# Kernel optimization log

Hardware: AMD Instinct MI355X
Metric: run time of the kernel (lower is better)

Reference implementation:

```python
import jax
import jax.numpy as jnp
from jax import lax

D_MODEL = 1024
BATCH = 16
SEQ = 256
DEPTH = 4
DEC_BATCH = 4
DEC_SEQ = 1024
PAST_LEN = 256

GRID_W = 64
N_MIXERS = 3
N_MLA_LAYERS = (DEPTH + 2) // 3
N_GMLP_LAYERS = (DEPTH + 1) // 3
N_SWA_LAYERS = DEPTH // 3
ALPHA = (2.0 * DEPTH) ** 0.25
BETA = (8.0 * DEPTH) ** -0.25
MLA_HEADS = 8
MLA_Q_LORA = 384
MLA_KV_LORA = 256
MLA_NOPE = 128
MLA_ROPE = 64
MLA_V = 128
GM_FF = 6 * D_MODEL
GM_HALF = GM_FF // 2
GM_GROUPS = 8
CHUNK = 128
SWA_HEADS = 16
SWA_KV_HEADS = 4
SWA_HEAD_DIM = 64
WINDOW = 128
BAND = 128
N_EXPERTS = 16
EXPERT_FF = 2 * D_MODEL
EC_CAPACITY = 2
Q_BLOCK = 128
ROPE_BASE = 10000.0
NEG_INF = -1e30
EPS = 1e-6
F32 = jnp.float32


def rms_norm(x, gain):
    x32 = x.astype(F32)
    y = x32 * lax.rsqrt(jnp.mean(x32 * x32, axis=-1, keepdims=True) + EPS)
    return y.astype(x.dtype) * gain


def layer_norm(x, gain, bias=None):
    x32 = x.astype(F32)
    mu = jnp.mean(x32, axis=-1, keepdims=True)
    var = jnp.mean(jnp.square(x32 - mu), axis=-1, keepdims=True)
    y = ((x32 - mu) * lax.rsqrt(var + EPS)).astype(x.dtype) * gain
    return y if bias is None else y + bias


def modulation(cond, w, b):
    m = jax.nn.silu(cond) @ w + b
    return jnp.split(m[:, None, :], 6, axis=-1)


def axial_rope(x):
    L, d = x.shape[1], x.shape[-1]
    rows = L // GRID_W
    t_row = jnp.repeat(jnp.arange(rows), GRID_W).astype(F32)
    t_col = jnp.tile(jnp.arange(GRID_W), rows).astype(F32)
    n_freq = d // 4
    inv_freq = ROPE_BASE ** (-jnp.arange(n_freq, dtype=F32) / n_freq)

    def rot(xa, t):
        ang = t[:, None] * inv_freq[None, :]
        cos = jnp.cos(ang)[None, :, None, :]
        sin = jnp.sin(ang)[None, :, None, :]
        x1, x2 = jnp.split(xa, 2, axis=-1)
        return jnp.concatenate([x1 * cos - x2 * sin, x2 * cos + x1 * sin], axis=-1)

    xr, xc = jnp.split(x.astype(F32), 2, axis=-1)
    return jnp.concatenate([rot(xr, t_row), rot(xc, t_col)], axis=-1).astype(x.dtype)


def dense_attn(q, k, v, scale, sink=None):
    B, Lq, Hk, G, dk = q.shape
    nq = Lq // Q_BLOCK
    qb = jnp.moveaxis(q.reshape(B, nq, Q_BLOCK, Hk, G, dk), 1, 0)

    def one_block(qi):
        s = jnp.einsum('bqhgd,bkhd->bhgqk', qi, k).astype(F32) * scale
        if sink is not None:
            sk = jnp.broadcast_to(sink.astype(F32)[None, :, :, None, None], s.shape[:-1] + (1,))
            p = jax.nn.softmax(jnp.concatenate([s, sk], axis=-1), axis=-1)[..., :-1]
        else:
            p = jax.nn.softmax(s, axis=-1)
        return jnp.einsum('bhgqk,bkhd->bqhgd', p.astype(v.dtype), v)

    o = lax.map(one_block, qb)
    return jnp.moveaxis(o, 0, 1).reshape(B, Lq, Hk * G * v.shape[-1])


def window_attn(q, k, v, k_ctx, v_ctx, sink, scale):
    B, L, Hk, G, d = q.shape
    Lc = k_ctx.shape[1]
    nb = L // BAND
    qb = q.reshape(B, nb, BAND, Hk, G, d)

    def band(t):
        tp = jnp.pad(t, ((0, 0), (BAND, BAND), (0, 0), (0, 0))).reshape(B, nb + 2, BAND, Hk, t.shape[-1])
        return jnp.concatenate([tp[:, :-2], tp[:, 1:-1], tp[:, 2:]], axis=2)

    kb, vb = band(k), band(v)
    qi = jnp.arange(BAND)[:, None]
    kj = jnp.arange(3 * BAND)[None, :]
    rel = kj - BAND - qi
    kpos = jnp.arange(nb)[:, None, None] * BAND + kj[None] - BAND
    valid = (jnp.abs(rel) <= WINDOW)[None] & (kpos >= 0) & (kpos < L)

    s_loc = jnp.einsum('bnqhgd,bnkhd->bnhgqk', qb, kb).astype(F32) * scale
    s_loc = jnp.where(valid[None, :, None, None], s_loc, NEG_INF)
    s_ctx = jnp.einsum('bnqhgd,bchd->bnhgqc', qb, k_ctx).astype(F32) * scale
    s_sink = jnp.broadcast_to(sink.astype(F32)[None, None, :, :, None, None], s_loc.shape[:-1] + (1,))
    p = jax.nn.softmax(jnp.concatenate([s_loc, s_ctx, s_sink], axis=-1), axis=-1)
    p_loc = p[..., :3 * BAND].astype(v.dtype)
    p_ctx = p[..., 3 * BAND:3 * BAND + Lc].astype(v.dtype)
    o = (jnp.einsum('bnhgqk,bnkhd->bnqhgd', p_loc, vb)
         + jnp.einsum('bnhgqc,bchd->bnqhgd', p_ctx, v_ctx))
    return o.reshape(B, L, Hk * G * d)


def mla_project(h, w_in, q_gain, kv_gain, w_q_up):
    z = h @ w_in
    c_q, c_kv, k_pe = jnp.split(z, [MLA_Q_LORA, MLA_Q_LORA + MLA_KV_LORA], axis=-1)
    q = jnp.einsum('blr,rhd->blhd', rms_norm(c_q, q_gain), w_q_up)
    return q, rms_norm(c_kv, kv_gain), k_pe


def mla_keys_values(c_kv, k_pe, w_kv_up):
    kv = jnp.einsum('blr,rhd->blhd', c_kv, w_kv_up)
    k_nope, v = jnp.split(kv, [MLA_NOPE], axis=-1)
    k_rope = jnp.broadcast_to(k_pe[:, :, None, :], k_nope.shape[:3] + (MLA_ROPE,))
    return jnp.concatenate([k_nope, k_rope], axis=-1), v


def mla_context(h, w_in, q_gain, kv_gain, w_q_up, w_kv_up, w_out):
    q, c_kv, k_pe = mla_project(h, w_in, q_gain, kv_gain, w_q_up)
    k, v = mla_keys_values(c_kv, k_pe, w_kv_up)
    o = dense_attn(q[:, :, :, None, :], k, v, (MLA_NOPE + MLA_ROPE) ** -0.5)
    return o @ w_out, c_kv, k_pe


def mla_latent(h, ckv_ctx, kpe_ctx, w_in, q_gain, kv_gain, w_q_up, w_kv_up, w_out):
    q, c_kv, k_pe = mla_project(h, w_in, q_gain, kv_gain, w_q_up)
    q = jnp.concatenate([q[..., :MLA_NOPE], axial_rope(q[..., MLA_NOPE:])], axis=-1)
    k_pe = axial_rope(k_pe[:, :, None, :])[:, :, 0, :]
    k_lat, v_lat = mla_keys_values(c_kv, k_pe, w_kv_up)
    k_ctx, v_ctx = mla_keys_values(ckv_ctx, kpe_ctx, w_kv_up)
    k = jnp.concatenate([k_ctx, k_lat], axis=1)
    v = jnp.concatenate([v_ctx, v_lat], axis=1)
    o = dense_attn(q[:, :, :, None, :], k, v, (MLA_NOPE + MLA_ROPE) ** -0.5)
    return o @ w_out


def gmlp(h, w_in, v_gain, w_s, b_s, w_out):
    B, L, _ = h.shape
    z = jax.nn.gelu(h @ w_in)
    u, v = jnp.split(z, 2, axis=-1)
    v = layer_norm(v, v_gain)
    nc = L // CHUNK
    v = v.reshape(B, nc, CHUNK, GM_GROUPS, GM_HALF // GM_GROUPS)
    mixed = jnp.einsum('gnm,bkmgc->bkngc', w_s, v) + b_s.T[None, None, :, :, None]
    return (u * mixed.reshape(B, L, GM_HALF)) @ w_out


def swa_project(h, w_qkv):
    B, L, _ = h.shape
    qkv = h @ w_qkv
    q, k, v = jnp.split(qkv, [SWA_HEADS * SWA_HEAD_DIM, (SWA_HEADS + SWA_KV_HEADS) * SWA_HEAD_DIM], axis=-1)
    return (q.reshape(B, L, SWA_HEADS, SWA_HEAD_DIM),
            k.reshape(B, L, SWA_KV_HEADS, SWA_HEAD_DIM),
            v.reshape(B, L, SWA_KV_HEADS, SWA_HEAD_DIM))


def swa_context(h, w_qkv, sink, w_out):
    B, L, _ = h.shape
    q, k, v = swa_project(h, w_qkv)
    G = SWA_HEADS // SWA_KV_HEADS
    o = dense_attn(q.reshape(B, L, SWA_KV_HEADS, G, SWA_HEAD_DIM), k, v,
                   SWA_HEAD_DIM ** -0.5, sink.reshape(SWA_KV_HEADS, G))
    return o @ w_out, k, v


def swa_latent(h, k_ctx, v_ctx, w_qkv, sink, w_out):
    B, L, _ = h.shape
    q, k, v = swa_project(h, w_qkv)
    q, k = axial_rope(q), axial_rope(k)
    G = SWA_HEADS // SWA_KV_HEADS
    o = window_attn(q.reshape(B, L, SWA_KV_HEADS, G, SWA_HEAD_DIM), k, v, k_ctx, v_ctx,
                    sink.reshape(SWA_KV_HEADS, G), SWA_HEAD_DIM ** -0.5)
    return o @ w_out


def ec_moe(h, router, w_gate, w_up, w_down):
    x = h.reshape(-1, h.shape[-1])
    n_tok = x.shape[0]
    cap = EC_CAPACITY * n_tok // N_EXPERTS
    aff = jax.nn.softmax((x @ router).astype(F32), axis=-1)
    gate, idx = lax.top_k(aff.T, cap)
    xe = x[idx]
    hid = jax.nn.silu(jnp.einsum('ecd,edf->ecf', xe, w_gate)) * jnp.einsum('ecd,edf->ecf', xe, w_up)
    ye = jnp.einsum('ecf,efd->ecd', hid, w_down) * gate[..., None].astype(x.dtype)
    out = jnp.zeros_like(x).at[idx.reshape(-1)].add(ye.reshape(-1, x.shape[-1]))
    return out.reshape(h.shape)


def setup_inputs(seed: int = 0) -> dict:
    key = jax.random.key(seed)
    keys = jax.random.split(key, 40)
    counter = iter(range(40))

    def nrm(shape, scale=1.0):
        return jax.random.normal(keys[next(counter)], shape, F32) * scale

    d = D_MODEL
    return {
        'x_prompt': nrm((BATCH, SEQ, d)),
        'x_sample': nrm((DEC_BATCH, DEC_SEQ, d)),
        'cache_mla_ckv': nrm((DEC_BATCH, N_MLA_LAYERS, PAST_LEN, MLA_KV_LORA)),
        'cache_mla_kpe': nrm((DEC_BATCH, N_MLA_LAYERS, PAST_LEN, MLA_ROPE)),
        'cache_swa_k': nrm((DEC_BATCH, N_SWA_LAYERS, PAST_LEN, SWA_KV_HEADS, SWA_HEAD_DIM)),
        'cache_swa_v': nrm((DEC_BATCH, N_SWA_LAYERS, PAST_LEN, SWA_KV_HEADS, SWA_HEAD_DIM)),
        'c': nrm((DEC_BATCH, d)),
        'c_ctx': nrm((d,)),
        'mod_w': nrm((DEPTH, d, 6 * d), 0.5 * d ** -0.5),
        'mod_b': nrm((DEPTH, 6 * d), 0.02),
        'ln_gain': 1.0 + nrm((DEPTH, 2, d), 0.02),
        'ln_bias': nrm((DEPTH, 2, d), 0.02),
        'mla_w_in': nrm((N_MLA_LAYERS, d, MLA_Q_LORA + MLA_KV_LORA + MLA_ROPE), d ** -0.5),
        'mla_q_gain': 1.0 + nrm((N_MLA_LAYERS, MLA_Q_LORA), 0.02),
        'mla_kv_gain': 1.0 + nrm((N_MLA_LAYERS, MLA_KV_LORA), 0.02),
        'mla_w_q_up': nrm((N_MLA_LAYERS, MLA_Q_LORA, MLA_HEADS, MLA_NOPE + MLA_ROPE), MLA_Q_LORA ** -0.5),
        'mla_w_kv_up': nrm((N_MLA_LAYERS, MLA_KV_LORA, MLA_HEADS, MLA_NOPE + MLA_V), MLA_KV_LORA ** -0.5),
        'mla_w_out': nrm((N_MLA_LAYERS, MLA_HEADS * MLA_V, d), BETA * (MLA_HEADS * MLA_V) ** -0.5),
        'gm_w_in': nrm((N_GMLP_LAYERS, d, GM_FF), d ** -0.5),
        'gm_v_gain': 1.0 + nrm((N_GMLP_LAYERS, GM_HALF), 0.02),
        'gm_w_s': nrm((N_GMLP_LAYERS, GM_GROUPS, CHUNK, CHUNK), 0.5 * CHUNK ** -0.5),
        'gm_b_s': 1.0 + nrm((N_GMLP_LAYERS, GM_GROUPS, CHUNK), 0.1),
        'gm_w_out': nrm((N_GMLP_LAYERS, GM_HALF, d), BETA * GM_HALF ** -0.5),
        'swa_w_qkv': nrm((N_SWA_LAYERS, d, (SWA_HEADS + 2 * SWA_KV_HEADS) * SWA_HEAD_DIM), d ** -0.5),
        'swa_sink': nrm((N_SWA_LAYERS, SWA_HEADS), 0.5),
# ... rest of the reference not shown
```

## Files before the change

### kernel.hip

```cpp
#include <hip/hip_runtime.h>
#include <stdint.h>
#include <stdio.h>

#ifndef N_LAUNCH_PER_PHASE
#define N_LAUNCH_PER_PHASE 0
#endif

#define DEVI __device__ __forceinline__
#define LAS __attribute__((address_space(3)))
typedef unsigned short bf16_t;
typedef short bf16x8 __attribute__((ext_vector_type(8)));
typedef float f32x4 __attribute__((ext_vector_type(4)));
typedef float f32x2 __attribute__((ext_vector_type(2)));
typedef unsigned u32x4 __attribute__((ext_vector_type(4)));
typedef unsigned u32x2 __attribute__((ext_vector_type(2)));
typedef LAS unsigned char lds_t;

constexpr int D = 1024;
constexpr int NTOK = 8192, NPR = 4096;
constexpr int NROWS_KV = 9216;
constexpr int DEPTH = 4;
constexpr float ALPHA_F = 1.681792830507429f;
constexpr float EPS_F = 1e-6f;
constexpr float LOG2E = 1.4426950408889634f;
// ... 389 lines not shown
        if (t + 1 < nk) asm volatile("s_waitcnt vmcnt(6)" ::: "memory");
        else asm volatile("s_waitcnt vmcnt(0)" ::: "memory");
        asm volatile("s_waitcnt lgkmcnt(0)" ::: "memory");
        __builtin_amdgcn_s_barrier();
        asm volatile("" ::: "memory");
        if (t + 2 < nk) { xd.issue(t + 2, s2, tid); wd.issue(t + 2, s2 + BM * 128, tid); }
        gemm_compute<BM, TRANS>(s0, s0 + BM * 128, acc, wr, wc, lane);
        lds_t* tmp = s0; s0 = s1; s1 = s2; s2 = tmp;
    }
    __syncthreads();
    { int t2 = tid; asm volatile("" : "+v"(t2));
      const int w2 = t2 >> 6; epi(acc, w2 >> 2, w2 & 3, t2 & 63); }
}

DEVI int swz32(int row) { return ((((row >> 2) ^ (row >> 3)) & 1) << 1) | ((row >> 2) & 1); }
template <int BM> struct XDma32 {
    static constexpr int NI = BM / 128;
    const bf16_t* base; unsigned off[NI];
    template <class RowFn> DEVI void init(const RowFn& rowfn, int tid) {
        const int w = tid >> 6, i = tid & 63;
        base = rowfn.base;
#pragma unroll
        for (int j = 0; j < NI; ++j) { const int row = 128 * j + 16 * w + (i >> 2); off[j] = rowfn.offset(row) + (((i & 3) ^ swz32(row)) << 3); }
    }
    DEVI void issue(int kt32, lds_t* img, int tid) const {
        lds_t* dst = img + (tid >> 6) * 1024 + (tid & 63) * 16;
#pragma unroll
        for (int j = 0; j < NI; ++j) __builtin_amdgcn_global_load_lds((const unsigned*)(base + off[j] + kt32 * 32), (LAS unsigned*)(dst + j * 8192), 16, 0, 0);
    }
};
template <int BM, bool TRANS>
DEVI void gemm_compute32(lds_t* ximg, lds_t* wimg, f32x4 (&acc)[BM / 32][4], int wr, int wc, int lane) {
    constexpr int TM = BM / 32;
    const int r16 = lane & 15, g = lane >> 4;
    const int c0 = (g ^ swz32(r16)) << 4;
    lds_t* xb = ximg + (wr * (BM / 2) + r16) * 64 + c0;
    lds_t* wb = wimg + (wc * 64 + r16) * 64 + c0;
    bf16x8 wf[4], xf[TM];
#pragma unroll
    for (int nb = 0; nb < 4; ++nb) wf[nb] = lds_ld128(wb + nb * 1024);
#pragma unroll
    for (int mb = 0; mb < TM; ++mb) xf[mb] = lds_ld128(xb + mb * 1024);
#pragma unroll
    for (int mb = 0; mb < TM; ++mb)
#pragma unroll
        for (int nb = 0; nb < 4; ++nb)
            acc[mb][nb] = TRANS ? __builtin_amdgcn_mfma_f32_16x16x32_bf16(wf[nb], xf[mb], acc[mb][nb], 0, 0, 0)
                                : __builtin_amdgcn_mfma_f32_16x16x32_bf16(xf[mb], wf[nb], acc[mb][nb], 0, 0, 0);
}
template <int BM, bool TRANS, class RowFn, class WRowFn, class Epi>
DEVI void gemm_unit_bb4(lds_t* lds, const RowFn& rowfn, const WRowFn& wrowfn, int nk2  , const Epi& epi, int tid_in) {
    int tid = tid_in; asm volatile("" : "+v"(tid));
    constexpr int TM = BM / 32;
    constexpr int XB = BM * 64, STAGE = XB + 256 * 64;
    static_assert(BM == 256, "the counted waits below assume 2 + 2 DMA instructions per sub-tile");
    const int lane = tid & 63, wave = tid >> 6, wr = wave >> 2, wc = wave & 3;
    XDma32<BM> xd; XDma32<256> wd;
    xd.init(rowfn, tid); wd.init(wrowfn, tid);
    f32x4 acc[TM][4];
#pragma unroll
    for (int i = 0; i < TM; ++i)
#pragma unroll
        for (int j = 0; j < 4; ++j) acc[i][j] = (f32x4){0.f, 0.f, 0.f, 0.f};
    __syncthreads();
#pragma unroll
    for (int t = 0; t < 3; ++t) if (t < nk2) { xd.issue(t, lds + t * STAGE, tid); wd.issue(t, lds + t * STAGE + XB, tid); }
    for (int t = 0; t < nk2; ++t) {
        const int rem = nk2 - 1 - t;
        if (rem >= 2) asm volatile("s_waitcnt vmcnt(8)" ::: "memory");
        else if (rem == 1) asm volatile("s_waitcnt vmcnt(4)" ::: "memory");
        else asm volatile("s_waitcnt vmcnt(0)" ::: "memory");
        asm volatile("s_waitcnt lgkmcnt(0)" ::: "memory");
        __builtin_amdgcn_s_barrier();
        asm volatile("" ::: "memory");
        if (t + 3 < nk2) { lds_t* st = lds + ((t + 3) & 3) * STAGE; xd.issue(t + 3, st, tid); wd.issue(t + 3, st + XB, tid); }
        lds_t* cur = lds + (t & 3) * STAGE;
        gemm_compute32<BM, TRANS>(cur, cur + XB, acc, wr, wc, lane);
    }
    __syncthreads();
    { int t2 = tid; asm volatile("" : "+v"(t2));
      const int w2 = t2 >> 6; epi(acc, w2 >> 2, w2 & 3, t2 & 63); }
}

DEVI void phase_modulation(const Params& p, lds_t* lds, int bid, int nblk, int tid) {
    LAS float* sc = (LAS float*)lds;
    LAS float* red = (LAS float*)(lds + 20480);
    __syncthreads();
    for (int i = tid; i < 5 * 1024; i += NTHREADS) {
        const int cnd = i >> 10, k = i & 1023;
        const float v = cnd == 0 ? p.c_ctx[k] : p.c[(cnd - 1) * 1024 + k];
        sc[i] = silu_f(v);
    }
    __syncthreads();
    const int cg = tid & 31, kg = tid >> 5;
    for (int u = bid; u < DEPTH * 48; u += nblk) {
        const int l = u / 48, n0 = (u % 48) * 128;
        const float* w = p.mod_w + (size_t)l * 1024 * 6144 + n0 + 4 * cg;
        f32x4 a[5];
#pragma unroll
        for (int c = 0; c < 5; ++c) a[c] = (f32x4){0.f, 0.f, 0.f, 0.f};
#pragma unroll 8
        for (int kk = 0; kk < 64; ++kk) {
            const int k = kg * 64 + kk;
            const f32x4 wv = *(const f32x4*)(w + (size_t)k * 6144);
#pragma unroll
            for (int c = 0; c < 5; ++c) a[c] += wv * sc[c * 1024 + k];
        }
#pragma unroll
        for (int c = 0; c < 5; ++c) *(LAS f32x4*)(red + (kg * 5 + c) * 128 + 4 * cg) = a[c];
        __syncthreads();
        for (int i = tid; i < 5 * 128; i += NTHREADS) {
            const int c = i >> 7, n = i & 127;
            float s = 0.f;
#pragma unroll
            for (int q = 0; q < 16; ++q) s += red[(q * 5 + c) * 128 + n];
            p.mod[(size_t)(l * 5 + c) * 6144 + n0 + n] = s + p.mod_b[l * 6144 + n0 + n];
        }
        __syncthreads();
    }
}


DEVI void wconv_tile(const float* W, bf16_t* Wt, int K, int N, int tk, int tn, lds_t* lds, int tid) {
    LAS bf16_t* s = (LAS bf16_t*)lds;
    __syncthreads();
#pragma unroll
    for (int i = 0; i < 2; ++i) {
        const int c = tid + NTHREADS * i, k = c >> 4, n4 = (c & 15) * 4;
        const f32x4 v = *(const f32x4*)(W + (size_t)(tk * 64 + k) * N + tn * 64 + n4);
#pragma unroll
        for (int q = 0; q < 4; ++q) s[(n4 + q) * 72 + k] = (bf16_t)(pk_bf16(v[q], 0.f) & 0xffffu);
    }
    __syncthreads();
    { const int n = tid >> 3, kc = tid & 7;
      const u32x4 v = *(LAS u32x4*)(s + n * 72 + kc * 8);
      *(u32x4*)(Wt + (size_t)(tn * 64 + n) * K + tk * 64 + kc * 8) = v; }
}
DEVI void phase_wconv(const Params& p, lds_t* lds, int bid, int nblk, int tid) {
    for (int it = bid; it < 4352; it += nblk) {
        int r = it; const float* W; bf16_t* Wt; int K, N;
        if (r < 352) { const int j = r / 176; r %= 176; W = p.mla_w_in + (size_t)j * 1024 * 704; Wt = p.WTI + (size_t)j * 704 * 1024; K = 1024; N = 704; }
        else if ((r -= 352) < 288) { const int j = r / 144; r %= 144; W = p.mla_w_q_up + (size_t)j * 384 * 1536; Wt = p.WTQ + (size_t)j * 1536 * 384; K = 384; N = 1536; }
        else if ((r -= 288) < 256) { const int j = r / 128; r %= 128; W = p.mla_w_kv_up + (size_t)j * 256 * 2048; Wt = p.WTKV + (size_t)j * 2048 * 256; K = 256; N = 2048; }
        else if ((r -= 256) < 512) { const int j = r / 256; r %= 256; W = p.mla_w_out + (size_t)j * 1024 * 1024; Wt = p.WTO + (size_t)j * 1024 * 1024; K = 1024; N = 1024; }
        else if ((r -= 512) < 1536) { W = p.gm_w_in; Wt = p.WTGI; K = 1024; N = 6144; }
        else if ((r -= 1536) < 768) { W = p.gm_w_out; Wt = p.WTGO; K = 3072; N = 1024; }
        else if ((r -= 768) < 384) { W = p.swa_w_qkv; Wt = p.WTSQ; K = 1024; N = 1536; }
        else { r -= 384; W = p.swa_w_out; Wt = p.WTSO; K = 1024; N = 1024; }
        const int ntn = N / 64;
        wconv_tile(W, Wt, K, N, r / ntn, r % ntn, lds, tid);
    }
}

DEVI void phase_prep(const Params& p, int bid, int nblk, int tid) {
    const int lane = tid & 63, wave = tid >> 6;
    for (int row = bid * 8 + wave; row < NTOK; row += nblk * 8) {
        const float* src = row < NPR ? p.x_prompt + (size_t)row * D : p.x_sample + (size_t)(row - NPR) * D;
        const int cnd = cond_of_row(row);
        const float* sh = modp(p, 0, cnd, 0); const float* scl = modp(p, 0, cnd, 1);
#pragma unroll
        for (int i = 0; i < 4; ++i) {
            const int col = lane * 4 + 256 * i;
            const f32x4 v = *(const f32x4*)(src + col);
            const f32x4 s = *(const f32x4*)(scl + col), b = *(const f32x4*)(sh + col);
            const f32x4 h = v * (s + 1.0f) + b;
            u32x2 o; o.x = pk_bf16(h[0], h[1]); o.y = pk_bf16(h[2], h[3]);
// ... 350 lines not shown
}

template <int BM> struct EpiQ { bf16_t* Q; int m0, n0; float scale;
    DEVI void operator()(f32x4 (&acc)[BM / 32][4], int wr, int wc, int lane) const {
        const int r16 = lane & 15, g = lane >> 4;
        const int ncol0 = n0 + wc * 64;
        if (m0 >= NPR && (ncol0 % 192) == 128) rope_tile<BM / 32>(acc, m0 + wr * (BM / 2), lane);
#pragma unroll
        for (int mb = 0; mb < BM / 32; ++mb) { const int row = m0 + wr * (BM / 2) + mb * 16 + r16;
#pragma unroll
            for (int nb = 0; nb < 4; ++nb) st_bf16x4(Q + (size_t)row * 1536 + ncol0 + nb * 16 + 4 * g, acc[mb][nb] * scale); }
    } };
template <int BM> struct EpiKN { bf16_t* KN; int m0, n0;
    DEVI void operator()(const f32x4 (&acc)[BM / 32][4], int wr, int wc, int lane) const {
        const int r16 = lane & 15, g = lane >> 4;
#pragma unroll
        for (int mb = 0; mb < BM / 32; ++mb) { const int row = m0 + wr * (BM / 2) + mb * 16 + r16;
#pragma unroll
            for (int nb = 0; nb < 4; ++nb) st_bf16x4(KN + (size_t)row * 1024 + n0 + wc * 64 + nb * 16 + 4 * g, acc[mb][nb]); }
    } };
template <int BM> struct EpiVT { bf16_t* VTP; bf16_t* VTS; int m0, n0;
    DEVI void operator()(const f32x4 (&acc)[BM / 32][4], int wr, int wc, int lane) const {
        const int r16 = lane & 15, g = lane >> 4;
#pragma unroll
        for (int mb = 0; mb < BM / 32; ++mb) { const int row = m0 + wr * (BM / 2) + mb * 16 + 4 * g;
            bf16_t* dst;
            if (row < NPR) dst = VTP + (size_t)(row >> 8) * (8 * 128 * 256) + (row & 255);
            else if (row < NTOK) dst = VTS + (size_t)((row - NPR) >> 10) * (8 * 128 * 1280) + 256 + ((row - NPR) & 1023);
            else dst = VTS + (size_t)((row - NTOK) >> 8) * (8 * 128 * 1280) + ((row - NTOK) & 255);
            const size_t ldk = row < NPR ? 256 : 1280;
#pragma unroll
            for (int nb = 0; nb < 4; ++nb) { const int col = n0 + wc * 64 + nb * 16 + r16;
                st_bf16x4(dst + (size_t)col * ldk, acc[mb][nb]); } }
    } };
DEVI void phase_mla_up(const Params& p, int j, lds_t* lds, int bid, int nblk, int tid) {
    const float qscale = 0.07216878364870322f * LOG2E;
    constexpr int MTQ = NTOK / GBM2, MTK = NROWS_KV / GBM2, NQ = MTQ * 6, NK = MTK * 4, NU = NQ + 2 * NK;
    for (int u = xcd_first_unit(bid, nblk); u < NU; u += nblk) {
        if (u < NQ) {
            const int mt = u % MTQ, nt = u / MTQ;
            RowLin rf{p.CQ + (size_t)mt * GBM2 * 384, 384u};
            RowLin wf{p.WTQ + (size_t)j * 1536 * 384 + (size_t)nt * 256 * 384, 384u};
            EpiQ<GBM2> epi{p.Q, mt * GBM2, nt * 256, qscale};
            gemm_unit_bb<GBM2, true>(lds, rf, wf, 6, epi, tid);
        } else if (u < NQ + NK) {
            const int v = u - NQ, mt = v % MTK, nt = v / MTK;
            RowLin rf{p.CKV + (size_t)mt * GBM2 * 256, 256u};
            RowKv wf{p.WTKV + (size_t)j * 2048 * 256, nt * 256, 0};
            EpiKN<GBM2> epi{p.KN, mt * GBM2, nt * 256};
            gemm_unit_bb<GBM2, true>(lds, rf, wf, 4, epi, tid);
        } else {
            const int v = u - NQ - NK, mt = v % MTK, nt = v / MTK;
            RowLin rf{p.CKV + (size_t)mt * GBM2 * 256, 256u};
            RowKv wf{p.WTKV + (size_t)j * 2048 * 256, nt * 256, 1};
            EpiVT<GBM2> epi{p.VTP, p.VTS, mt * GBM2, nt * 256};
            gemm_unit_bb<GBM2, false>(lds, rf, wf, 4, epi, tid);
        }
    }
}

struct EpiRes { float* T; const float* X0; const float* mod; int layer, m0, n0;
    DEVI void operator()(const f32x4 (&acc)[4][4], int wr, int wc, int lane) const {
        const int r16 = lane & 15, g = lane >> 4;
        const int cnd = cond_of_row(m0);
        const float* gt = mod + ((size_t)(layer * 5 + cnd) * 6 + 2) * 1024;
#pragma unroll
        for (int nb = 0; nb < 4; ++nb) { const int col = n0 + wc * 64 + nb * 16 + 4 * g; const f32x4 gv = *(const f32x4*)(gt + col);
#pragma unroll
            for (int mb = 0; mb < 4; ++mb) { const size_t o = (size_t)(m0 + wr * 64 + mb * 16 + r16) * 1024 + col;
                *(f32x4*)(T + o) = *(const f32x4*)(X0 + o) * ALPHA_F + gv * acc[mb][nb]; } }
    } };
DEVI void phase_out_proj(const Params& p, int layer, const bf16_t* A, int K, const bf16_t* Wt, lds_t* lds, int bid, int nblk, int tid) {
    constexpr int NU = 64 * 4;
    for (int u = xcd_first_unit(bid, nblk); u < NU; u += nblk) {
        const int mt = u & 63, nt = u >> 6;
        RowLin rf{A + (size_t)mt * 128 * K, (unsigned)K};
        RowLin wf{Wt + (size_t)nt * 256 * K, (unsigned)K};
        const float* xres = layer ? p.X0 : (mt * 128 < NPR ? p.x_prompt : p.x_sample - (size_t)NPR * D);
        EpiRes epi{p.T, xres, p.mod, layer, mt * 128, nt * 256};
        gemm_unit_bb3<128, true>(lds, rf, wf, K / 64, epi, tid);
    }
}

template <int BM> struct EpiGU { bf16_t* U; int m0, n0;
    DEVI void operator()(const f32x4 (&acc)[BM / 32][4], int wr, int wc, int lane) const {
        const int r16 = lane & 15, g = lane >> 4;
#pragma unroll
        for (int mb = 0; mb < BM / 32; ++mb) { const int row = m0 + wr * (BM / 2) + mb * 16 + r16;
#pragma unroll
            for (int nb = 0; nb < 4; ++nb) { f32x4 v = acc[mb][nb];
                v[0] = gelu_tanh_f(v[0]); v[1] = gelu_tanh_f(v[1]); v[2] = gelu_tanh_f(v[2]); v[3] = gelu_tanh_f(v[3]);
                st_bf16x4(U + (size_t)row * 3072 + n0 + wc * 64 + nb * 16 + 4 * g, v); } }
    } };
template <int BM> struct EpiGV { bf16_t* GVT; float* GST; int m0, n0;
    DEVI void operator()(const f32x4 (&acc)[BM / 32][4], int wr, int wc, int lane) const {
        const int r16 = lane & 15, g = lane >> 4;
        const int part = (n0 >> 6) + wc;
#pragma unroll
        for (int mb = 0; mb < BM / 32; ++mb) { const int row = m0 + wr * (BM / 2) + mb * 16 + 4 * g;
            f32x4 s = (f32x4){0.f, 0.f, 0.f, 0.f}, q = s;
#pragma unroll
            for (int nb = 0; nb < 4; ++nb) { f32x4 v = acc[mb][nb];
                v[0] = gelu_tanh_f(v[0]); v[1] = gelu_tanh_f(v[1]); v[2] = gelu_tanh_f(v[2]); v[3] = gelu_tanh_f(v[3]);
                s += v; q += v * v;
                const int col = n0 + wc * 64 + nb * 16 + r16;
                st_bf16x4(GVT + ((size_t)(row >> 7) * 3072 + col) * 128 + (row & 127), v); }
#pragma unroll
            for (int o = 1; o < 16; o <<= 1) {
#pragma unroll
                for (int r = 0; r < 4; ++r) { s[r] += __shfl_xor(s[r], o); q[r] += __shfl_xor(q[r], o); } }
            if (r16 == 0) {
#pragma unroll
                for (int r = 0; r < 4; ++r) { f32x2 w; w.x = s[r]; w.y = q[r]; *(f32x2*)(GST + ((size_t)(row + r) * 48 + part) * 2) = w; } }
        }
    } };
DEVI void phase_gm_win(const Params& p, lds_t* lds, int bid, int nblk, int tid) {
    constexpr int MT = NTOK / GBM2, NU = MT * 24;
    for (int u = xcd_first_unit(bid, nblk); u < NU; u += nblk) {
        const int mt = u % MT, nt = u / MT;
        RowLin rf{p.H + (size_t)mt * GBM2 * 1024, 1024u};
        RowLin wf{p.WTGI + (size_t)nt * 256 * 1024, 1024u};
        if (nt < 12) { EpiGU<GBM2> epi{p.U, mt * GBM2, nt * 256}; gemm_unit_bb<GBM2, true>(lds, rf, wf, 16, epi, tid); }
        else { EpiGV<GBM2> epi{p.GVT, p.GST, mt * GBM2, (nt - 12) * 256}; gemm_unit_bb<GBM2, false>(lds, rf, wf, 16, epi, tid); }
    }
}

template <int BM> struct EpiSQ { bf16_t* Q; int m0, n0; float scale;
    DEVI void operator()(f32x4 (&acc)[BM / 32][4], int wr, int wc, int lane) const {
        const int r16 = lane & 15, g = lane >> 4;
        if (m0 >= NPR) rope_tile<BM / 32>(acc, m0 + wr * (BM / 2), lane);
#pragma unroll
        for (int mb = 0; mb < BM / 32; ++mb) { const int row = m0 + wr * (BM / 2) + mb * 16 + r16;
#pragma unroll
            for (int nb = 0; nb < 4; ++nb) st_bf16x4(Q + (size_t)row * 1024 + n0 + wc * 64 + nb * 16 + 4 * g, acc[mb][nb] * scale); }
    } };
template <int BM> struct EpiSK { bf16_t* SK; float* out; int m0;
    DEVI void operator()(f32x4 (&acc)[BM / 32][4], int wr, int wc, int lane) const {
        const int r16 = lane & 15, g = lane >> 4;
        if (m0 >= NPR) rope_tile<BM / 32>(acc, m0 + wr * (BM / 2), lane);
#pragma unroll
        for (int mb = 0; mb < BM / 32; ++mb) { const int row = m0 + wr * (BM / 2) + mb * 16 + r16;
#pragma unroll
            for (int nb = 0; nb < 4; ++nb) { const int col = wc * 64 + nb * 16 + 4 * g;
                if (m0 < NPR) *(f32x4*)(out + OUT_SK + (size_t)row * 256 + col) = acc[mb][nb];
                st_bf16x4(SK + (size_t)row * 256 + col, acc[mb][nb]); } }
    } };
template <int BM> struct EpiSV { bf16_t* SVTP; bf16_t* SVTS; float* out; int m0;
    DEVI void operator()(const f32x4 (&acc)[BM / 32][4], int wr, int wc, int lane) const {
        const int r16 = lane & 15, g = lane >> 4;
#pragma unroll
        for (int mb = 0; mb < BM / 32; ++mb) { const int row = m0 + wr * (BM / 2) + mb * 16 + 4 * g;
            bf16_t* dst; size_t ldk;
            if (row < NPR) { dst = SVTP + (size_t)(row >> 8) * (4 * 64 * 256) + (row & 255); ldk = 256; }
            else { dst = SVTS + (size_t)((row - NPR) >> 10) * (4 * 64 * 1280) + 256 + ((row - NPR) & 1023); ldk = 1280; }
#pragma unroll
            for (int nb = 0; nb < 4; ++nb) { const int col = wc * 64 + nb * 16 + r16;
                st_bf16x4(dst + (size_t)col * ldk, acc[mb][nb]);
                if (row < NPR) {
#pragma unroll
                    for (int r = 0; r < 4; ++r) out[OUT_SV + (size_t)(row + r) * 256 + col] = acc[mb][nb][r]; } } }
    } };
DEVI void phase_swa_qkv(const Params& p, lds_t* lds, int bid, int nblk, int tid) {
    constexpr int MT = NTOK / GBM2, NU = MT * 6;
    for (int u = xcd_first_unit(bid, nblk); u < NU; u += nblk) {
        const int mt = u % MT, nt = u / MT;
        RowLin rf{p.H + (size_t)mt * GBM2 * 1024, 1024u};
        RowLin wf{p.WTSQ + (size_t)nt * 256 * 1024, 1024u};
        if (nt < 4) { EpiSQ<GBM2> epi{p.Q, mt * GBM2, nt * 256, 0.125f * LOG2E}; gemm_unit_bb<GBM2, true>(lds, rf, wf, 16, epi, tid); }
        else if (nt == 4) { EpiSK<GBM2> epi{p.SK, p.out, mt * GBM2}; gemm_unit_bb<GBM2, true>(lds, rf, wf, 16, epi, tid); }
        else { EpiSV<GBM2> epi{p.SVTP, p.SVTS, p.out, mt * GBM2}; gemm_unit_bb<GBM2, false>(lds, rf, wf, 16, epi, tid); }
    }
}

template <int BM> struct EpiHid { bf16_t* HID; int e, mt, nt;
    DEVI void operator()(const f32x4 (&acc)[BM / 32][4], int wr, int wc, int lane) const {
        const int r16 = lane & 15, g = lane >> 4;
#pragma unroll
        for (int mb = 0; mb < BM / 32; ++mb) { const size_t row = (size_t)e * 1024 + mt * BM + wr * (BM / 2) + mb * 16 + r16;
            u32x4 w;
            { const f32x4 gv = acc[mb][0], uv = acc[mb][2]; w.x = pk_bf16(silu_f(gv[0]) * uv[0], silu_f(gv[1]) * uv[1]); w.y = pk_bf16(silu_f(gv[2]) * uv[2], silu_f(gv[3]) * uv[3]); }
            { const f32x4 gv = acc[mb][1], uv = acc[mb][3]; w.z = pk_bf16(silu_f(gv[0]) * uv[0], silu_f(gv[1]) * uv[1]); w.w = pk_bf16(silu_f(gv[2]) * uv[2], silu_f(gv[3]) * uv[3]); }
            *(u32x4*)(HID + row * 2048 + nt * 128 + wc * 32 + 8 * g) = w; }
    } };
template <int DBG = 0> DEVI void phase_moe_up(const Params& p, int layer, lds_t* lds, int bid, int nblk, int tid) {
    constexpr int MT = 1024 / GBM2, NU = 16 * MT * 16;
#define DEC_MU(u_, rf_, wf_) do { const int e_ = (u_) / (MT * 16), w_ = (u_) % (MT * 16), mt_ = w_ % MT, nt_ = w_ / MT; \
        rf_ = RowGather{p.H2, p.IDX + e_ * 1024 + mt_ * GBM2}; wf_ = WMoe{p.moe_w_gate, p.moe_w_up, ((size_t)layer * 16 + e_) * 1024 * 2048 + nt_ * 128}; } while (0)
    int u = xcd_first_unit(bid, nblk);
    RowGather rf, rfn; WMoe wf, wfn;
    for (; u < NU; u += nblk) {
        const int e = u / (MT * 16), w = u % (MT * 16), mt = w % MT, nt = w / MT;
        DEC_MU(u, rf, wf);
        EpiHid<GBM2> epi{p.HID, e, mt, nt};
        gemm_unit<GBM2, true>(lds, rf, wf, 2048u, 16, epi, tid);
    }
#undef DEC_MU
}
template <int BM> struct EpiYe { bf16_t* YE; const float* GATEV; int e, mt, nt;
    DEVI void operator()(const f32x4 (&acc)[BM / 32][4], int wr, int wc, int lane) const {
        const int r16 = lane & 15, g = lane >> 4;
#pragma unroll
        for (int mb = 0; mb < BM / 32; ++mb) { const size_t row = (size_t)e * 1024 + mt * BM + wr * (BM / 2) + mb * 16 + r16;
            const float gt = GATEV[row];
#pragma unroll
            for (int np = 0; np < 2; ++np) {
                const f32x4 a = acc[mb][2 * np] * gt, b = acc[mb][2 * np + 1] * gt;
                u32x4 w; w.x = pk_bf16(a[0], a[1]); w.y = pk_bf16(a[2], a[3]); w.z = pk_bf16(b[0], b[1]); w.w = pk_bf16(b[2], b[3]);
// ... 113 lines not shown
#pragma unroll
            for (int r = 0; r < 4; ++r) { const float pv = fexp2(s[i][r] - mn); s[i][r] = pv; ps += pv; }
        l = l * alpha + ps;
#pragma unroll
        for (int i = 0; i < DV / 16; ++i) o[i] = o[i] * alpha;
#pragma unroll
        for (int grp = 0; grp < 2; ++grp) {
            u32x4 pw;
            pw.x = pk_bf16(s[grp * 2][0], s[grp * 2][1]); pw.y = pk_bf16(s[grp * 2][2], s[grp * 2][3]);
            pw.z = pk_bf16(s[grp * 2 + 1][0], s[grp * 2 + 1][1]); pw.w = pk_bf16(s[grp * 2 + 1][2], s[grp * 2 + 1][3]);
            bf16x8 pf; __builtin_memcpy(&pf, &pw, 16);
#pragma unroll
            for (int dvb = 0; dvb < DV / 16; ++dvb) {
                const bf16x8 vf = lds_ld128(cur + C::KT_BYTES + r16 * 128 + dvb * 2048 + (((vc0 ^ (4 * grp)) ^ (dvb & 1)) << 4));
                o[dvb] = __builtin_amdgcn_mfma_f32_16x16x32_bf16(vf, pf, o[dvb], 0, 0, 0);
            }
        }
    }
    l += __shfl_xor(l, 16); l += __shfl_xor(l, 32);
    const float inv = frcp(l);
    bf16_t* orow = Op + (size_t)(wave * 16 + r16) * ldo + 4 * g;
#pragma unroll
    for (int dvb = 0; dvb < DV / 16; ++dvb) st_bf16x4(orow + dvb * 16, o[dvb] * inv);
}

struct KSrcMla { const bf16_t* KN; const bf16_t* KPE; int h;
    DEVI const bf16_t* operator()(int krow, int ch) const { return ch < 16 ? KN + (size_t)krow * 1024 + h * 128 + ch * 8 : KPE + (size_t)krow * 64 + (ch - 16) * 8; } };
struct KSrcSwa { const bf16_t* SK; int kvh;
    DEVI const bf16_t* operator()(int krow, int ch) const { return SK + (size_t)krow * 256 + kvh * 64 + ch * 8; } };

DEVI void phase_mla_attn(const Params& p, lds_t* lds, int bid, int nblk, int tid) {
    for (int u = xcd_first_unit(bid, nblk); u < 512; u += nblk) {
        if (u < 256) {
            const int b = u >> 6, h = (u >> 3) & 7, qt = u & 7;
            const int qrow0 = NPR + b * 1024 + qt * 128;
            KSrcMla ks{p.KN, p.KPE, h};
            AttnSeg sg{4, NTOK + b * 256, 0, 16, NPR + b * 1024, 256, 0};
            attn_unit<192, 128, false>(lds, p.Q + (size_t)qrow0 * 1536 + h * 192, 1536, ks, p.VTS + (size_t)(b * 8 + h) * 128 * 1280, 1280, sg, 0, 0.f, false,
                                       p.O + (size_t)qrow0 * 1024 + h * 128, 1024, tid);
        } else {
            const int v = u - 256, b = v >> 4, h = (v >> 1) & 7, qt = v & 1;
            const int qrow0 = b * 256 + qt * 128;
            KSrcMla ks{p.KN, p.KPE, h};
            AttnSeg sg{0, 0, 0, 4, b * 256, 0, 0};
            attn_unit<192, 128, false>(lds, p.Q + (size_t)qrow0 * 1536 + h * 192, 1536, ks, p.VTP + (size_t)(b * 8 + h) * 128 * 256, 256, sg, 0, 0.f, false,
                                       p.O + (size_t)qrow0 * 1024 + h * 128, 1024, tid);
        }
    }
}
DEVI void phase_swa_attn(const Params& p, lds_t* lds, int bid, int nblk, int tid) {
    for (int u = xcd_first_unit(bid, nblk); u < 1024; u += nblk) {
        const int w = u >> 8, idx = ((u >> 9) << 8) | (u & 255);
        if ((w & 1) == 0) {
            const int b = idx >> 7, hq = (idx >> 3) & 15, qt = idx & 7, kvh = hq >> 2;
            const int qs = qt * 128, qrow0 = NPR + b * 1024 + qs;
            const int lo = qs >= 128 ? qs - 128 : 0, hi = qs + 256 <= 1024 ? qs + 256 : 1024;
            KSrcSwa ks{p.SK, kvh};
            AttnSeg sg{4, NTOK + b * 256, 0, (hi - lo) >> 6, NPR + b * 1024 + lo, 256 + lo, lo};
            attn_unit<64, 64, true>(lds, p.Q + (size_t)qrow0 * 1024 + hq * 64, 1024, ks, p.SVTS + (size_t)(b * 4 + kvh) * 64 * 1280, 1280, sg, qs,
                                    p.swa_sink[hq] * LOG2E, true, p.O + (size_t)qrow0 * 1024 + hq * 64, 1024, tid);
        } else {
            const int b = idx >> 5, hq = (idx >> 1) & 15, qt = idx & 1, kvh = hq >> 2;
            const int qrow0 = b * 256 + qt * 128;
            KSrcSwa ks{p.SK, kvh};
            AttnSeg sg{0, 0, 0, 4, b * 256, 0, 0};
            attn_unit<64, 64, false>(lds, p.Q + (size_t)qrow0 * 1024 + hq * 64, 1024, ks, p.SVTP + (size_t)(b * 4 + kvh) * 64 * 256, 256, sg, 0,
                                     p.swa_sink[hq] * LOG2E, true, p.O + (size_t)qrow0 * 1024 + hq * 64, 1024, tid);
        }
    }
}

DEVI void phase_gm_spatial(const Params& p, lds_t* lds, int bid, int nblk, int tid) {
    const int lane = tid & 63, wave = tid >> 6, r16 = lane & 15, g = lane >> 4, wr = wave >> 2, wc = wave & 3;
    lds_t* aimg = lds;
    lds_t* vimg = lds + 32768;
    LAS float* mean = (LAS float*)(lds + 65536);
    LAS float* rstd = mean + 128;
    LAS float* biasp = rstd + 128;
    LAS float* bpart = biasp + 128;
    for (int u = xcd_first_unit(bid, nblk); u < 512; u += nblk) {
        const int chunk = u >> 3, grp = u & 7;
        __syncthreads();
        if (tid < 128) {
            const float* gs = p.GST + (size_t)(chunk * 128 + tid) * 96;
            float s = 0.f, q = 0.f;
            for (int i = 0; i < 48; ++i) { s += gs[2 * i]; q += gs[2 * i + 1]; }
            const float mu = s * (1.0f / 3072.0f);
            const float var = q * (1.0f / 3072.0f) - mu * mu;
            mean[tid] = mu; rstd[tid] = rsqrtf(fmaxf(var, 0.f) + EPS_F);
        }
        __syncthreads();
        {
            const int n = tid >> 2, mq = tid & 3;
            const float* ws = p.gm_w_s + ((size_t)grp * 128 + n) * 128 + mq * 32;
            float bp = 0.f;
#pragma unroll
            for (int c4 = 0; c4 < 4; ++c4) {
                const f32x4 w0 = *(const f32x4*)(ws + c4 * 8), w1 = *(const f32x4*)(ws + c4 * 8 + 4);
                const int m0 = mq * 32 + c4 * 8;
                float a[8];
#pragma unroll
                for (int i = 0; i < 4; ++i) { a[i] = w0[i] * rstd[m0 + i]; a[4 + i] = w1[i] * rstd[m0 + 4 + i]; }
                u32x4 v; v.x = pk_bf16(a[0], a[1]); v.y = pk_bf16(a[2], a[3]); v.z = pk_bf16(a[4], a[5]); v.w = pk_bf16(a[6], a[7]);
#pragma unroll
                for (int i = 0; i < 4; ++i) { const unsigned wd = i == 0 ? v.x : i == 1 ? v.y : i == 2 ? v.z : v.w; bp += bf_lo(wd) * mean[m0 + 2 * i] + bf_hi(wd) * mean[m0 + 2 * i + 1]; }
                const int kc = m0 >> 3;
                lds_st128(aimg + (kc >> 3) * 16384 + img_off(n, kc & 7), v);
            }
            bpart[mq * 128 + n] = bp;
        }
        __syncthreads();
        if (tid < 128) biasp[tid] = bpart[tid] + bpart[128 + tid] + bpart[256 + tid] + bpart[384 + tid];
        for (int cs = 0; cs < 3; ++cs) {
            __syncthreads();
            {
                const bf16_t* src = p.GVT + ((size_t)chunk * 3072 + grp * 384 + cs * 128) * 128;
#pragma unroll
                for (int i = 0; i < 4; ++i) { const int c = tid + NTHREADS * i, row = c >> 4, kc = c & 15;
                    const u32x4 v = *(const u32x4*)(src + (size_t)row * 128 + kc * 8);
                    lds_st128(vimg + (kc >> 3) * 16384 + img_off(row, kc & 7), v); }
            }
            __syncthreads();
            f32x4 acc[4][2];
#pragma unroll
            for (int i = 0; i < 4; ++i) { acc[i][0] = (f32x4){0.f, 0.f, 0.f, 0.f}; acc[i][1] = acc[i][0]; }
#pragma unroll
            for (int kh = 0; kh < 2; ++kh)
#pragma unroll
                for (int s = 0; s < 2; ++s) {
                    bf16x8 af[4], vf[2];
#pragma unroll
                    for (int mb = 0; mb < 4; ++mb) af[mb] = lds_ld128(aimg + kh * 16384 + img_off(wr * 64 + mb * 16 + r16, 4 * s + g));
#pragma unroll
                    for (int nb = 0; nb < 2; ++nb) vf[nb] = lds_ld128(vimg + kh * 16384 + img_off(wc * 32 + nb * 16 + r16, 4 * s + g));
#pragma unroll
                    for (int mb = 0; mb < 4; ++mb)
#pragma unroll
                        for (int nb = 0; nb < 2; ++nb) acc[mb][nb] = __builtin_amdgcn_mfma_f32_16x16x32_bf16(vf[nb], af[mb], acc[mb][nb], 0, 0, 0);
                }
#pragma unroll
            for (int mb = 0; mb < 4; ++mb) {
                const int n = wr * 64 + mb * 16 + r16;
                const float bp = biasp[n], bs = p.gm_b_s[grp * 128 + n];
                const size_t row = (size_t)chunk * 128 + n;
#pragma unroll
                for (int nb = 0; nb < 2; ++nb) {
                    const int col = grp * 384 + cs * 128 + wc * 32 + nb * 16 + 4 * g;
                    const f32x4 gn = *(const f32x4*)(p.gm_v_gain + col);
                    const u32x2 uw = *(const u32x2*)(p.U + row * 3072 + col);
                    f32x4 t;
                    t[0] = bf_lo(uw.x) * (gn[0] * (acc[mb][nb][0] - bp) + bs);
                    t[1] = bf_hi(uw.x) * (gn[1] * (acc[mb][nb][1] - bp) + bs);
                    t[2] = bf_lo(uw.y) * (gn[2] * (acc[mb][nb][2] - bp) + bs);
                    t[3] = bf_hi(uw.y) * (gn[3] * (acc[mb][nb][3] - bp) + bs);
                    st_bf16x4(p.TT + row * 3072 + col, t);
                }
            }
        }
    }
}

constexpr int N_PHASES = 2 + 10 * DEPTH;
__global__ void __launch_bounds__(NTHREADS, 2) fwd_kernel(Params p_kernarg) {
    extern __shared__ __attribute__((aligned(16))) unsigned char smem[];
    lds_t* lds = (lds_t*)smem;
    const int tid0 = threadIdx.x, bid0 = blockIdx.x, nblk0 = gridDim.x;
    const int wave0 = __builtin_amdgcn_readfirstlane(tid0 >> 6);
    volatile LAS unsigned* misc = (volatile LAS unsigned*)(lds + LDS_MAIN);
    if (tid0 == 0) { misc[0] = 0u; misc[1] = 0u; misc[2] = 0u; misc[3] = 0u; }
// ... 140 lines not shown
```

Before: 2.250 ms.

## Replace gMLP input GEMM with persistent 256x256 ping-pong pipelined GEMM

Adds a new persistent GEMM engine that uses 256x256 tiles split into four 128x128 quadrants. It runs an 8-wave ping-pong schedule with direct global-to-LDS loads, a swizzled LDS layout, and prefetch of the next unit's operands across tile boundaries. The gMLP input projection phase is moved onto this engine. The V half is computed transposed (weights as A, tokens as B) so the transposed GVT store and the per-row statistics map cleanly. Partial statistics per row drop from 48 to 24, and the spatial phase is updated to match. The intent is to raise MFMA utilisation and cut prologue/epilogue overhead, at the cost of a much more complex barrier and waitcnt protocol and higher register pressure.

```diff
diff --git a/kernel.hip b/kernel.hip
--- a/kernel.hip
+++ b/kernel.hip
@@ -495,6 +495,110 @@
       const int w2 = t2 >> 6; epi(acc, w2 >> 2, w2 & 3, t2 & 63); }
 }
 
+namespace pg8 {
+constexpr int BM = 256, BK = 64, HALF = 128, HTB = HALF * BK * 2  , STAGE_BYTES = 8 * HTB;
+DEVI int lds_byte(int r, int c) { const int st = (r >> 4) * 2 + (c >> 5), rr = r & 15, cc = c & 31, ob = rr * 64 + cc * 2; return st * 1024 + (ob ^ (((ob >> 9) & 1) << 5)); }
+DEVI void stage_rc(int b, int& R, int& C) { const int st = b / 1024, sb = b % 1024, swz = sb ^ (((sb >> 9) & 1) << 5); R = (st >> 1) * 16 + swz / 64; C = (st & 1) * 32 + (swz % 64) / 2; }
+DEVI int perm32(int rho) { const int n = rho >> 4, i = rho & 15; return 8 * (i >> 2) + 4 * n + (i & 3); }
+struct Unit { int pm, pn, aux; };
+
+template <class Epi, class Sched>
+DEVI void gemm_phase(lds_t* lds, const int ldk  , const int nt  , const Sched& S, const Epi& E, const int tid) {
+    const int wid = __builtin_amdgcn_readfirstlane(tid >> 6), lane = tid & 63, wr = wid >> 2, wc = wid & 3, fr = lane & 15, fq = lane >> 4;
+    unsigned voffA[2], voffB[2];
+#pragma unroll
+    for (int i = 0; i < 2; ++i) { int R, C; stage_rc(tid * 16 + i * 8192, R, C); const int Rb = Epi::PERM ? ((R & ~31) + perm32(R & 31)) : R;
+        voffA[i] = (unsigned)(R * ldk + C) * 2u; voffB[i] = (unsigned)(Rb * ldk + C) * 2u; }
+    const size_t kstep = (size_t)(BK * 2);
+    const size_t hstep = (size_t)HALF * ldk * 2;
+    const unsigned ldsw = (unsigned)wid * 1024u;
+    const int aoff = lds_byte(wr * 64 + fr, fq * 8), boff = lds_byte(wc * 32 + fr, fq * 8);
+#define PG8_SA(b, h) (((b) * 2 + (h)) * HTB)
+#define PG8_SB(b, h) ((4 + (b) * 2 + (h)) * HTB)
+#define PG8_STAGE(bufoff, gbase, voff) do { _Pragma("unroll") for (int _i = 0; _i < 2; ++_i) \
+        __builtin_amdgcn_global_load_lds((const unsigned*)((const char*)(gbase) + (voff)[_i]), (LAS unsigned*)(lds + (bufoff) + ldsw + _i * 8192), 16, 0, 0); } while (0)
+#define PG8_LDA(dst, b, h) do { _Pragma("unroll") for (int m = 0; m < 4; ++m) _Pragma("unroll") for (int k = 0; k < 2; ++k) dst[m][k] = *(const LAS bf16x8*)(lds + PG8_SA(b, h) + aoff + m * 2048 + k * 1024); } while (0)
+#define PG8_LDB(dst, b, h) do { _Pragma("unroll") for (int n = 0; n < 2; ++n) _Pragma("unroll") for (int k = 0; k < 2; ++k) dst[n][k] = *(const LAS bf16x8*)(lds + PG8_SB(b, h) + boff + n * 2048 + k * 1024); } while (0)
+#define PG8_MMA(ai, bj, At, Bt) do { __builtin_amdgcn_s_setprio(1); _Pragma("unroll") for (int m = 0; m < 4; ++m) _Pragma("unroll") for (int n = 0; n < 2; ++n) _Pragma("unroll") for (int k = 0; k < 2; ++k) \
+        acc[ai][bj][m][n] = __builtin_amdgcn_mfma_f32_16x16x32_bf16(Bt[n][k], At[m][k], acc[ai][bj][m][n], 0, 0, 0); __builtin_amdgcn_s_setprio(0); } while (0)
+#define PG8_WAIT_V(n) asm volatile("s_waitcnt vmcnt(" #n ")" ::: "memory")
+#define PG8_WAIT_L(n) asm volatile("s_waitcnt lgkmcnt(" #n ")" ::: "memory")
+#define PG8_BAR __builtin_amdgcn_s_barrier()
+#define PG8_SCHED __builtin_amdgcn_sched_barrier(0)
+    Unit cur, nxt; int ui = 0;
+    __syncthreads();
+    if (!S.next(0, cur)) return;
+    f32x4 acc[2][2][4][2];
+#pragma unroll
+    for (int a = 0; a < 2; ++a)
+#pragma unroll
+        for (int b = 0; b < 2; ++b)
+#pragma unroll
+            for (int m = 0; m < 4; ++m)
+#pragma unroll
+                for (int n = 0; n < 2; ++n) acc[a][b][m][n] = (f32x4){0.f, 0.f, 0.f, 0.f};
+    bf16x8 At[4][2], B0[2][2], B1[2][2];
+    const char* cA; const char* cB;
+    S.ptrs(cur, cA, cB);
+    PG8_STAGE(PG8_SB(0, 0), cB, voffB); PG8_STAGE(PG8_SA(0, 0), cA, voffA); PG8_STAGE(PG8_SB(0, 1), cB + hstep, voffB); PG8_STAGE(PG8_SA(0, 1), cA + hstep, voffA);
+    if (wr == 1) PG8_BAR;
+    PG8_WAIT_V(4); PG8_BAR;
+    PG8_STAGE(PG8_SB(1, 0), cB + kstep, voffB); PG8_STAGE(PG8_SA(1, 0), cA + kstep, voffA); PG8_STAGE(PG8_SB(1, 1), cB + hstep + kstep, voffB);
+    PG8_WAIT_V(6); PG8_BAR;
+    for (;;) {
+        const bool has_next = S.next(ui + 1, nxt);
+        const char* nA = cA; const char* nB = cB;
+        if (has_next) S.ptrs(nxt, nA, nB);
+        for (int t = 0; t < nt; t += 2) {
+            const bool last = (t == nt - 2);
+            const char* a1 = cA + (size_t)(t + 1) * kstep;
+            const char* a2 = last ? nA : cA + (size_t)(t + 2) * kstep; const char* b2 = last ? nB : cB + (size_t)(t + 2) * kstep;
+            const char* a3 = a2 + kstep; const char* b3 = b2 + kstep;
+            PG8_LDB(B0, 0, 0); PG8_SCHED; PG8_LDA(At, 0, 0); PG8_STAGE(PG8_SA(1, 1), a1 + hstep, voffA);
+            PG8_WAIT_L(8); PG8_BAR; PG8_WAIT_L(0); PG8_MMA(0, 0, At, B0); PG8_BAR; PG8_SCHED;
+            PG8_LDB(B1, 0, 1); PG8_STAGE(PG8_SB(0, 0), b2, voffB);
+            PG8_BAR; PG8_WAIT_L(0); PG8_MMA(0, 1, At, B1); PG8_BAR;
+            PG8_LDA(At, 0, 1); PG8_STAGE(PG8_SA(0, 0), a2, voffA);
+            PG8_BAR; PG8_WAIT_L(0); PG8_MMA(1, 0, At, B0); PG8_BAR; PG8_SCHED;
+            PG8_STAGE(PG8_SB(0, 1), b2 + hstep, voffB);
+            PG8_WAIT_V(6); PG8_BAR; PG8_MMA(1, 1, At, B1); PG8_BAR;
+            PG8_LDB(B0, 1, 0); PG8_SCHED; PG8_LDA(At, 1, 0); PG8_STAGE(PG8_SA(0, 1), a2 + hstep, voffA);
+            PG8_WAIT_L(8); PG8_BAR; PG8_WAIT_L(0); PG8_MMA(0, 0, At, B0); PG8_BAR; PG8_SCHED;
+            PG8_LDB(B1, 1, 1); PG8_STAGE(PG8_SB(1, 0), b3, voffB);
+            PG8_BAR; PG8_WAIT_L(0); PG8_MMA(0, 1, At, B1); PG8_BAR;
+            PG8_LDA(At, 1, 1); PG8_STAGE(PG8_SA(1, 0), a3, voffA);
+            PG8_BAR; PG8_WAIT_L(0); PG8_MMA(1, 0, At, B0); PG8_BAR; PG8_SCHED;
+            PG8_STAGE(PG8_SB(1, 1), b3 + hstep, voffB);
+            PG8_WAIT_V(6); PG8_BAR; PG8_MMA(1, 1, At, B1); PG8_BAR;
+        }
+        E(acc, cur, wr, wc, fr, fq);
+        if (!has_next) break;
+#pragma unroll
+        for (int a = 0; a < 2; ++a)
+#pragma unroll
+            for (int b = 0; b < 2; ++b)
+#pragma unroll
+                for (int m = 0; m < 4; ++m)
+#pragma unroll
+                    for (int n = 0; n < 2; ++n) acc[a][b][m][n] = (f32x4){0.f, 0.f, 0.f, 0.f};
+        cur = nxt; cA = nA; cB = nB; ++ui;
+    }
+    PG8_WAIT_V(0);
+    if (wr == 0) PG8_BAR;
+    PG8_BAR;
+#undef PG8_SA
+#undef PG8_SB
+#undef PG8_STAGE
+#undef PG8_LDA
+#undef PG8_LDB
+#undef PG8_MMA
+#undef PG8_WAIT_V
+#undef PG8_WAIT_L
+#undef PG8_BAR
+#undef PG8_SCHED
+}
+}
+
 DEVI void phase_modulation(const Params& p, lds_t* lds, int bid, int nblk, int tid) {
     LAS float* sc = (LAS float*)lds;
     LAS float* red = (LAS float*)(lds + 20480);
@@ -1011,47 +1115,53 @@
     }
 }
 
-template <int BM> struct EpiGU { bf16_t* U; int m0, n0;
-    DEVI void operator()(const f32x4 (&acc)[BM / 32][4], int wr, int wc, int lane) const {
-        const int r16 = lane & 15, g = lane >> 4;
-#pragma unroll
-        for (int mb = 0; mb < BM / 32; ++mb) { const int row = m0 + wr * (BM / 2) + mb * 16 + r16;
-#pragma unroll
-            for (int nb = 0; nb < 4; ++nb) { f32x4 v = acc[mb][nb];
-                v[0] = gelu_tanh_f(v[0]); v[1] = gelu_tanh_f(v[1]); v[2] = gelu_tanh_f(v[2]); v[3] = gelu_tanh_f(v[3]);
-                st_bf16x4(U + (size_t)row * 3072 + n0 + wc * 64 + nb * 16 + 4 * g, v); } }
-    } };
-template <int BM> struct EpiGV { bf16_t* GVT; float* GST; int m0, n0;
-    DEVI void operator()(const f32x4 (&acc)[BM / 32][4], int wr, int wc, int lane) const {
-        const int r16 = lane & 15, g = lane >> 4;
-        const int part = (n0 >> 6) + wc;
-#pragma unroll
-        for (int mb = 0; mb < BM / 32; ++mb) { const int row = m0 + wr * (BM / 2) + mb * 16 + 4 * g;
-            f32x4 s = (f32x4){0.f, 0.f, 0.f, 0.f}, q = s;
-#pragma unroll
-            for (int nb = 0; nb < 4; ++nb) { f32x4 v = acc[mb][nb];
-                v[0] = gelu_tanh_f(v[0]); v[1] = gelu_tanh_f(v[1]); v[2] = gelu_tanh_f(v[2]); v[3] = gelu_tanh_f(v[3]);
-                s += v; q += v * v;
-                const int col = n0 + wc * 64 + nb * 16 + r16;
-                st_bf16x4(GVT + ((size_t)(row >> 7) * 3072 + col) * 128 + (row & 127), v); }
-#pragma unroll
-            for (int o = 1; o < 16; o <<= 1) {
-#pragma unroll
-                for (int r = 0; r < 4; ++r) { s[r] += __shfl_xor(s[r], o); q[r] += __shfl_xor(q[r], o); } }
-            if (r16 == 0) {
-#pragma unroll
-                for (int r = 0; r < 4; ++r) { f32x2 w; w.x = s[r]; w.y = q[r]; *(f32x2*)(GST + ((size_t)(row + r) * 48 + part) * 2) = w; } }
+struct SchedGmWin { const bf16_t* H; const bf16_t* W; int v0, G;
+    DEVI bool next(int i, pg8::Unit& u) const {
+        const int L = i * G + v0; if (L >= 768) return false;
+        if (L < 384) { const int g = L >> 5, w = L & 31; u.pm = (g & 3) * 8 + (w & 7); u.pn = (g >> 2) * 4 + (w >> 3); u.aux = 0; }
+        else { const int g = (L - 384) >> 5, w = L & 31; u.pm = (g % 3) * 4 + (w & 3); u.pn = (g / 3) * 8 + (w >> 2); u.aux = 1; }
+        return true; }
+    DEVI void ptrs(const pg8::Unit& u, const char*& a, const char*& b) const {
+        if (u.aux == 0) { a = (const char*)(H + (size_t)u.pm * 256 * 1024); b = (const char*)(W + (size_t)u.pn * 256 * 1024); }
+        else { a = (const char*)(W + (size_t)(3072 + u.pm * 256) * 1024); b = (const char*)(H + (size_t)u.pn * 256 * 1024); } }
+};
+struct EpiGmWin { static constexpr bool PERM = true; bf16_t* U; bf16_t* GVT; float* GST;
+    DEVI void operator()(const f32x4 (&acc)[2][2][4][2], const pg8::Unit& u, int wr, int wc, int fr_in, int fq_in) const {
+        int ln = fr_in | (fq_in << 4); asm volatile("" : "+v"(ln));
+        const int fr = ln & 15, fq = ln >> 4;
+        const bool vhalf = u.aux != 0;
+#pragma unroll
+        for (int bj = 0; bj < 2; ++bj) {
+            f32x4 s0 = (f32x4){0.f, 0.f, 0.f, 0.f}, s1 = s0, q0 = s0, q1 = s0;
+            const int cpos = u.pn * 256 + bj * 128 + wc * 32 + 8 * fq;
+#pragma unroll
+            for (int ai = 0; ai < 2; ++ai)
+#pragma unroll
+                for (int m = 0; m < 4; ++m) { const int r = u.pm * 256 + ai * 128 + wr * 64 + m * 16 + fr;
+                    f32x4 a = acc[ai][bj][m][0], b = acc[ai][bj][m][1];
+#pragma unroll
+                    for (int j = 0; j < 4; ++j) { a[j] = gelu_tanh_f(a[j]); b[j] = gelu_tanh_f(b[j]); }
+                    u32x4 w; w.x = pk_bf16(a[0], a[1]); w.y = pk_bf16(a[2], a[3]); w.z = pk_bf16(b[0], b[1]); w.w = pk_bf16(b[2], b[3]);
+                    if (!vhalf) *(u32x4*)(U + (size_t)r * 3072 + cpos) = w;
+                    else { s0 += a; q0 += a * a; s1 += b; q1 += b * b; *(u32x4*)(GVT + ((size_t)(cpos >> 7) * 3072 + r) * 128 + (cpos & 127)) = w; }
+                    __builtin_amdgcn_sched_barrier(0); }
+            if (vhalf) {
+#pragma unroll
+                for (int o = 1; o < 16; o <<= 1)
+#pragma unroll
+                    for (int j = 0; j < 4; ++j) { s0[j] += __shfl_xor(s0[j], o); q0[j] += __shfl_xor(q0[j], o); s1[j] += __shfl_xor(s1[j], o); q1[j] += __shfl_xor(q1[j], o); }
+                if (fr == 0) { const int part = u.pm * 2 + wr;
+#pragma unroll
+                    for (int j = 0; j < 4; ++j) { f32x2 w2; w2.x = s0[j]; w2.y = q0[j]; *(f32x2*)(GST + ((size_t)(cpos + j) * 24 + part) * 2) = w2;
+                                                  f32x2 w3; w3.x = s1[j]; w3.y = q1[j]; *(f32x2*)(GST + ((size_t)(cpos + 4 + j) * 24 + part) * 2) = w3; } }
+            }
+            __builtin_amdgcn_sched_barrier(0);
         }
     } };
 DEVI void phase_gm_win(const Params& p, lds_t* lds, int bid, int nblk, int tid) {
-    constexpr int MT = NTOK / GBM2, NU = MT * 24;
-    for (int u = xcd_first_unit(bid, nblk); u < NU; u += nblk) {
-        const int mt = u % MT, nt = u / MT;
-        RowLin rf{p.H + (size_t)mt * GBM2 * 1024, 1024u};
-        RowLin wf{p.WTGI + (size_t)nt * 256 * 1024, 1024u};
-        if (nt < 12) { EpiGU<GBM2> epi{p.U, mt * GBM2, nt * 256}; gemm_unit_bb<GBM2, true>(lds, rf, wf, 16, epi, tid); }
-        else { EpiGV<GBM2> epi{p.GVT, p.GST, mt * GBM2, (nt - 12) * 256}; gemm_unit_bb<GBM2, false>(lds, rf, wf, 16, epi, tid); }
-    }
+    SchedGmWin S{p.H, p.WTGI, xcd_first_unit(bid, nblk), nblk};
+    EpiGmWin E{p.U, p.GVT, p.GST};
+    pg8::gemm_phase(lds, 1024, 16, S, E, tid);
 }
 
 template <int BM> struct EpiSQ { bf16_t* Q; int m0, n0; float scale;
@@ -1331,9 +1441,9 @@
         const int chunk = u >> 3, grp = u & 7;
         __syncthreads();
         if (tid < 128) {
-            const float* gs = p.GST + (size_t)(chunk * 128 + tid) * 96;
+            const float* gs = p.GST + (size_t)(chunk * 128 + tid) * 48;
             float s = 0.f, q = 0.f;
-            for (int i = 0; i < 48; ++i) { s += gs[2 * i]; q += gs[2 * i + 1]; }
+            for (int i = 0; i < 24; ++i) { s += gs[2 * i]; q += gs[2 * i + 1]; }
             const float mu = s * (1.0f / 3072.0f);
             const float var = q * (1.0f / 3072.0f) - mu * mu;
             mean[tid] = mu; rstd[tid] = rsqrtf(fmaxf(var, 0.f) + EPS_F);
```

Result: no change. 2.207 ms (-1.9%).
